# Optimization experiments

Measured on AMD Instinct MI355X. Metric: run time of the kernel, lower is better.

Reference implementation:

```python
"""Two-layer interleaved hybrid backbone block for a diffusion / flow-matching generator over latent tokens.

Inputs:
  x      (BATCH, SEQ, D_MODEL)      noisy latent tokens (flattened grid, row = t // GRID_W, col = t % GRID_W)
  c      (BATCH, D_MODEL)           per-sample conditioning vector (timestep + pooled condition)
  ctx    (BATCH, CTX_LEN, D_MODEL)  context tokens (un-noised prefix of the same trunk)
  c_ctx  (D_MODEL,)                 learned constant modulation vector for context tokens
  plus all learned parameters (stacked per layer / per mixer type).
Output:
  (BATCH, SEQ, D_MODEL) latent stream after DEPTH layers.

Layer i uses token mixer (i mod 2): 0 = windowed GQA with per-head sink logit (banded 128-blocks),
1 = differential attention (swept over 128-query blocks). Every layer is followed by a squared-ReLU MLP.
Post-normalisation with DeepNorm: x <- LayerNorm(alpha * x + gate * sublayer(modulate(x))).
"""
import math
import jax, jax.numpy as jnp
from jax import lax

D_MODEL = 1024
BATCH = 16
SEQ = 2048
DEPTH = 2

GRID_W = 64
CTX_LEN = 256
N_MIXERS = 2
BLOCK = 128
WINDOW = 128
HEAD_DIM = 64
A_HEADS = D_MODEL // HEAD_DIM
A_KV_HEADS = max(1, A_HEADS // 8)
B_HEADS = D_MODEL // (2 * HEAD_DIM)
D_FF = 4 * D_MODEL
N_MOD = 6
ROPE_BASE = 10000.0
LN_EPS = 1e-5
SUBLN_EPS = 1e-5
NEG_INF = -1e30
DEEPNORM_ALPHA = (2 * DEPTH) ** 0.25
DEEPNORM_BETA = (8 * DEPTH) ** -0.25
N_A_LAYERS = (DEPTH + 1) // 2
N_B_LAYERS = DEPTH // 2


def layer_norm(x, g, b):
    x32 = x.astype(jnp.float32)
    mu = jnp.mean(x32, axis=-1, keepdims=True)
    var = jnp.mean(jnp.square(x32 - mu), axis=-1, keepdims=True)
    return ((x32 - mu) * lax.rsqrt(var + LN_EPS) * g + b).astype(x.dtype)


def axial_rope_tables(L):
    rows = L // GRID_W
    row = jnp.repeat(jnp.arange(rows, dtype=jnp.float32), GRID_W)
    col = jnp.tile(jnp.arange(GRID_W, dtype=jnp.float32), rows)
    n_freq = HEAD_DIM // 4
    inv = ROPE_BASE ** (-jnp.arange(n_freq, dtype=jnp.float32) / n_freq)
    ang = jnp.concatenate([row[:, None] * inv, col[:, None] * inv], axis=-1)
    return jnp.cos(ang), jnp.sin(ang)


def apply_rope(x, cos, sin):
    L = x.shape[1]
    shp = (1, L) + (1,) * (x.ndim - 3) + (HEAD_DIM // 2,)
    cs = cos.reshape(shp).astype(x.dtype)
    sn = sin.reshape(shp).astype(x.dtype)
    x1, x2 = jnp.split(x, 2, axis=-1)
    return jnp.concatenate([x1 * cs - x2 * sn, x1 * sn + x2 * cs], axis=-1)


def softmax_with_sink(s, sink):
    m = jnp.maximum(jnp.max(s, axis=-1, keepdims=True), sink)
    p = jnp.exp(s - m)
    return p / (jnp.sum(p, axis=-1, keepdims=True) + jnp.exp(sink - m))


def window_gqa(hx, hc, wq, wk, wv, wo, sink, cos, sin, need_ctx):
    B, L, _ = hx.shape
    C = hc.shape[1]
    G = A_HEADS // A_KV_HEADS
    nb = L // BLOCK
    scale = HEAD_DIM ** -0.5
    q = apply_rope((hx @ wq).reshape(B, L, A_KV_HEADS, G, HEAD_DIM), cos, sin)
    k = apply_rope((hx @ wk).reshape(B, L, A_KV_HEADS, HEAD_DIM), cos, sin)
    v = (hx @ wv).reshape(B, L, A_KV_HEADS, HEAD_DIM)
    kc = (hc @ wk).reshape(B, C, A_KV_HEADS, HEAD_DIM)
    vc = (hc @ wv).reshape(B, C, A_KV_HEADS, HEAD_DIM)
    sink_f = sink.astype(jnp.float32).reshape(A_KV_HEADS, G, 1, 1)
    pad = ((0, 0), (BLOCK, BLOCK), (0, 0), (0, 0))
    kp = jnp.pad(k, pad)
    vp = jnp.pad(v, pad)
    qb = jnp.moveaxis(q.reshape(B, nb, BLOCK, A_KV_HEADS, G, HEAD_DIM), 1, 0)
    qi = jnp.arange(BLOCK)[:, None]
    kj = jnp.arange(3 * BLOCK)[None, :]
    rel = qi + BLOCK - kj

    def block_fn(args):
        n, qblk = args
        kblk = lax.dynamic_slice_in_dim(kp, n * BLOCK, 3 * BLOCK, axis=1)
        vblk = lax.dynamic_slice_in_dim(vp, n * BLOCK, 3 * BLOCK, axis=1)
        kpos = n * BLOCK - BLOCK + kj
        valid = (jnp.abs(rel) <= WINDOW) & (kpos >= 0) & (kpos < L)
        s_lat = jnp.einsum('bqhgd,bkhd->bhgqk', qblk, kblk).astype(jnp.float32) * scale
        s_lat = jnp.where(valid, s_lat, NEG_INF)
        s_ctx = jnp.einsum('bqhgd,bchd->bhgqc', qblk, kc).astype(jnp.float32) * scale
        p = softmax_with_sink(jnp.concatenate([s_lat, s_ctx], axis=-1), sink_f).astype(v.dtype)
        o = jnp.einsum('bhgqk,bkhd->bqhgd', p[..., :3 * BLOCK], vblk)
        return o + jnp.einsum('bhgqc,bchd->bqhgd', p[..., 3 * BLOCK:], vc)

    ob = lax.map(block_fn, (jnp.arange(nb), qb))
    out_x = jnp.moveaxis(ob, 0, 1).reshape(B, L, A_HEADS * HEAD_DIM) @ wo
    out_c = None
    if need_ctx:
        qc = (hc @ wq).reshape(B, C, A_KV_HEADS, G, HEAD_DIM)
        s = jnp.einsum('bqhgd,bkhd->bhgqk', qc, kc).astype(jnp.float32) * scale
        p = softmax_with_sink(s, sink_f).astype(vc.dtype)
        out_c = jnp.einsum('bhgqk,bkhd->bqhgd', p, vc).reshape(B, C, A_HEADS * HEAD_DIM) @ wo
    return out_x, out_c


def diff_attention(hx, hc, wq, wk, wv, wo, lq1, lk1, lq2, lk2, subln_g, lam_init, cos, sin, need_ctx):
    B, L, _ = hx.shape
    C = hc.shape[1]
    H, d = B_HEADS, HEAD_DIM
    nb = L // BLOCK
    scale = d ** -0.5
    q = apply_rope((hx @ wq).reshape(B, L, H, 2, d), cos, sin)
    k = apply_rope((hx @ wk).reshape(B, L, H, 2, d), cos, sin)
    v = (hx @ wv).reshape(B, L, H, 2 * d)
    kc = (hc @ wk).reshape(B, C, H, 2, d)
    vc = (hc @ wv).reshape(B, C, H, 2 * d)
    lam = (jnp.exp(jnp.sum((lq1 * lk1).astype(jnp.float32)))
           - jnp.exp(jnp.sum((lq2 * lk2).astype(jnp.float32))) + lam_init)
    k_all = jnp.concatenate([k, kc], axis=1)
    v_all = jnp.concatenate([v, vc], axis=1)

    def diff_weights(qblk, keys):
        s = jnp.einsum('bqhtd,bkhtd->bhtqk', qblk, keys).astype(jnp.float32) * scale
        p = jax.nn.softmax(s, axis=-1)
        return p[:, :, 0] - lam * p[:, :, 1]

    def block_fn(qblk):
        a = diff_weights(qblk, k_all).astype(v.dtype)
        return jnp.einsum('bhqk,bkhe->bqhe', a, v_all)

    qb = jnp.moveaxis(q.reshape(B, nb, BLOCK, H, 2, d), 1, 0)
    ob = lax.map(block_fn, qb)
    ox = jnp.moveaxis(ob, 0, 1).reshape(B, L, H, 2 * d)

    def head_out(o):
        n = o.shape[1]
        o32 = o.astype(jnp.float32)
        o32 = o32 * lax.rsqrt(jnp.mean(jnp.square(o32), axis=-1, keepdims=True) + SUBLN_EPS)
        o32 = o32 * subln_g * (1.0 - lam_init)
        return o32.astype(o.dtype).reshape(B, n, H * 2 * d) @ wo

    out_x = head_out(ox)
    out_c = None
    if need_ctx:
        qc = (hc @ wq).reshape(B, C, H, 2, d)
        a = diff_weights(qc, kc).astype(vc.dtype)
        out_c = head_out(jnp.einsum('bhqk,bkhe->bqhe', a, vc))
    return out_x, out_c


def sqrelu_mlp(h, w1, w2):
    return jnp.square(jax.nn.relu(h @ w1)) @ w2


def setup_inputs(seed: int = 0) -> dict:
    key = jax.random.key(seed)
    ks = jax.random.split(key, 32)
    D = D_MODEL
    f32 = jnp.float32

    def nrm(k, shape, fan_in, gain=1.0):
        return jax.random.normal(k, shape, f32) * (gain * fan_in ** -0.5)

    def small(k, shape, s):
        return jax.random.normal(k, shape, f32) * s

    return {
        'x': jax.random.normal(ks[0], (BATCH, SEQ, D), f32),
        'c': jax.random.normal(ks[1], (BATCH, D), f32),
        'ctx': jax.random.normal(ks[2], (BATCH, CTX_LEN, D), f32),
        'c_ctx': jax.random.normal(ks[3], (D,), f32),
        'w_ada': nrm(ks[4], (DEPTH, D, N_MOD * D), D, 0.5),
        'b_ada': small(ks[5], (DEPTH, N_MOD * D), 0.02),
        'ln1_g': 1.0 + small(ks[6], (DEPTH, D), 0.05),
        'ln1_b': small(ks[7], (DEPTH, D), 0.02),
        'ln2_g': 1.0 + small(ks[8], (DEPTH, D), 0.05),
        'ln2_b': small(ks[9], (DEPTH, D), 0.02),
        'a_wq': nrm(ks[10], (N_A_LAYERS, D, A_HEADS * HEAD_DIM), D),
        'a_wk': nrm(ks[11], (N_A_LAYERS, D, A_KV_HEADS * HEAD_DIM), D),
        'a_wv': nrm(ks[12], (N_A_LAYERS, D, A_KV_HEADS * HEAD_DIM), D),
        'a_wo': nrm(ks[13], (N_A_LAYERS, A_HEADS * HEAD_DIM, D), A_HEADS * HEAD_DIM, DEEPNORM_BETA),
        'a_sink': small(ks[14], (N_A_LAYERS, A_HEADS), 1.0),
        'b_wq': nrm(ks[15], (N_B_LAYERS, D, B_HEADS * 2 * HEAD_DIM), D),
        'b_wk': nrm(ks[16], (N_B_LAYERS, D, B_HEADS * 2 * HEAD_DIM), D),
        'b_wv': nrm(ks[17], (N_B_LAYERS, D, B_HEADS * 2 * HEAD_DIM), D),
        'b_wo': nrm(ks[18], (N_B_LAYERS, B_HEADS * 2 * HEAD_DIM, D), B_HEADS * 2 * HEAD_DIM, DEEPNORM_BETA),
        'b_lq1': small(ks[19], (N_B_LAYERS, HEAD_DIM), 0.1),
        'b_lk1': small(ks[20], (N_B_LAYERS, HEAD_DIM), 0.1),
        'b_lq2': small(ks[21], (N_B_LAYERS, HEAD_DIM), 0.1),
        'b_lk2': small(ks[22], (N_B_LAYERS, HEAD_DIM), 0.1),
        'b_subln_g': 1.0 + small(ks[23], (N_B_LAYERS, 2 * HEAD_DIM), 0.05),
        'mlp_w1': nrm(ks[24], (DEPTH, D, D_FF), D),
        'mlp_w2': nrm(ks[25], (DEPTH, D_FF, D), D_FF, DEEPNORM_BETA),
    }


def reference(x, c, ctx, c_ctx, w_ada, b_ada, ln1_g, ln1_b, ln2_g, ln2_b,
              a_wq, a_wk, a_wv, a_wo, a_sink,
              b_wq, b_wk, b_wv, b_wo, b_lq1, b_lk1, b_lq2, b_lk2, b_subln_g,
              mlp_w1, mlp_w2):
    L = x.shape[1]
    cos, sin = axial_rope_tables(L)
    alpha = DEEPNORM_ALPHA
    for i in range(DEPTH):
        need_ctx = i < DEPTH - 1
        mod_x = jax.nn.silu(c) @ w_ada[i] + b_ada[i]
        mod_c = jax.nn.silu(c_ctx) @ w_ada[i] + b_ada[i]
        sh1, sc1, g1, sh2, sc2, g2 = jnp.split(mod_x[:, None, :], N_MOD, axis=-1)
        csh1, csc1, cg1, csh2, csc2, cg2 = jnp.split(mod_c, N_MOD, axis=-1)
        hx = x * (1.0 + sc1) + sh1
        hc = ctx * (1.0 + csc1) + csh1
        j = i // N_MIXERS
        if i % N_MIXERS == 0:
            ax, ac = window_gqa(hx, hc, a_wq[j], a_wk[j], a_wv[j], a_wo[j], a_sink[j], cos, sin, need_ctx)
        else:
            lam_init = 0.8 - 0.6 * math.exp(-0.3 * i)
            ax, ac = diff_attention(hx, hc, b_wq[j], b_wk[j], b_wv[j], b_wo[j],
                                    b_lq1[j], b_lk1[j], b_lq2[j], b_lk2[j], b_subln_g[j],
                                    lam_init, cos, sin, need_ctx)
        x = layer_norm(alpha * x + g1 * ax, ln1_g[i], ln1_b[i])
        fx = sqrelu_mlp(x * (1.0 + sc2) + sh2, mlp_w1[i], mlp_w2[i])
        x = layer_norm(alpha * x + g2 * fx, ln2_g[i], ln2_b[i])
        if need_ctx:
            ctx = layer_norm(alpha * ctx + cg1 * ac, ln1_g[i], ln1_b[i])
            fc = sqrelu_mlp(ctx * (1.0 + csc2) + csh2, mlp_w1[i], mlp_w2[i])
            ctx = layer_norm(alpha * ctx + cg2 * fc, ln2_g[i], ln2_b[i])
    return x
```

## Files before the change

### kernel.hip

```cpp
#include <hip/hip_runtime.h>
#include <hip/hip_cooperative_groups.h>
#include <cstdio>
#include <cstdint>
namespace cg = cooperative_groups;

constexpr int NB = 16, SEQ = 2048, CTXL = 256, DM = 1024, FF = 4096;
constexpr int ML = NB * SEQ, MC = NB * CTXL, MT = ML + MC;
constexpr int NMODC = 6 * DM;
constexpr float LOG2E = 1.4426950408889634f;
constexpr float DN_ALPHA = 1.4142135623730951f;
constexpr float LAM_INIT = 0.35550906759096926f;

namespace pg8 {
#define PG8_LAS __attribute__((address_space(3)))
typedef unsigned short bf16_t;
typedef short bf16x8 __attribute__((ext_vector_type(8)));
typedef float f32x4 __attribute__((ext_vector_type(4)));
typedef unsigned u32x4 __attribute__((ext_vector_type(4)));
constexpr int BM = 256, BK = 64, HALF = 128, HTB = HALF * BK * 2  , STAGE_BYTES = 8 * HTB, NXCD = 8, WGM = 8;

__host__ __device__ __forceinline__ int lds_byte(int r, int c) { const int st = (r >> 4) * 2 + (c >> 5), rr = r & 15, cc = c & 31, ob = rr * 64 + cc * 2; return st * 1024 + (ob ^ (((ob >> 9) & 1) << 5)); }
__host__ __device__ __forceinline__ void stage_rc(int b, int& R, int& C) { const int st = b / 1024, sb = b % 1024, swz = sb ^ (((sb >> 9) & 1) << 5); R = (st >> 1) * 16 + swz / 64; C = (st & 1) * 32 + (swz % 64) / 2; }
__host__ __device__ __forceinline__ int perm32(int rho) { const int n = rho >> 4, i = rho & 15; return 8 * (i >> 2) + 4 * n + (i & 3); }

struct Unit { int pm, pn; };
struct Gemm { const bf16_t* A; const bf16_t* Bt; int M, N, K; };

struct StaticOrder {
    int nM, nN, nwg, G, c;
    __host__ __device__ void init(int M, int N, int G_, int c_) { nM = M / BM; nN = N / BM; nwg = nM * nN; G = G_; c = c_; }
    __host__ __device__ bool next(int i, Unit& u) const {
        const long L = (long)i * G + c; if (L >= nwg) return false;
        int wgid = (int)L; { const int q = nwg / NXCD, r = nwg % NXCD, xcd = wgid % NXCD, off = wgid / NXCD; wgid = (xcd < r ? xcd * (q + 1) : r * (q + 1) + (xcd - r) * q) + off; }
        const int nig = WGM * nN, gid = wgid / nig, fm = gid * WGM, gsz = (nM - fm) < WGM ? (nM - fm) : WGM;
        u.pm = fm + ((wgid % nig) % gsz); u.pn = (wgid % nig) / gsz; return true;
    }
    __device__ __forceinline__ void a_ready(const Unit&) const {}
    __device__ __forceinline__ void done(const Unit&) const {}
};

__device__ __forceinline__ unsigned cvt_pk_bf16(float lo, float hi) { unsigned r; asm volatile("v_cvt_pk_bf16_f32 %0, %1, %2" : "=v"(r) : "v"(lo), "v"(hi)); return r; }
typedef float f32x2 __attribute__((ext_vector_type(2)));
typedef unsigned u32x2 __attribute__((ext_vector_type(2)));
struct EpiQKV {
    static constexpr bool PERM = true, AFTER_DRAIN = false;
    bf16_t *Q, *Kb, *Vb; int KW; float qscale;
    __device__ __forceinline__ void operator()(const f32x4 (&acc)[2][2][4][2], const Unit& u, int wr, int wc, int fr, int fq) const {
        const int row0 = u.pm * BM + wr * 64 + fr;
        const bool latent = (u.pm * BM) < ML;
        float invf[4];
#pragma unroll
        for (int e = 0; e < 4; ++e) invf[e] = __builtin_amdgcn_exp2f(-(float)(4 * fq + e) * (13.287712379549449f / 16.0f));
#pragma unroll
        for (int bj = 0; bj < 2; ++bj) {
            const int ctile = u.pn * BM + bj * HALF;
            bf16_t* dst; int ld, cbase; bool rope; float sc;
            if (ctile < DM) { dst = Q; ld = DM; cbase = ctile; rope = true; sc = qscale; }
            else if (ctile < DM + KW) { dst = Kb; ld = KW; cbase = ctile - DM; rope = true; sc = 1.f; }
            else { dst = Vb; ld = KW; cbase = ctile - DM - KW; rope = false; sc = 1.f; }
            rope = rope && latent;
            const int col0 = cbase + wc * 32 + 8 * fq;
#pragma unroll
            for (int ai = 0; ai < 2; ++ai)
#pragma unroll
                for (int m = 0; m < 4; ++m) {
                    const int row = row0 + ai * HALF + m * 16;
                    f32x4 v0 = acc[ai][bj][m][0], v1 = acc[ai][bj][m][1];
                    if (rope) {
                        const int t = row & (SEQ - 1);
                        const float pos = (float)((wc & 1) ? (t & 63) : (t >> 6));
                        f32x4 o0, o1;
#pragma unroll
                        for (int e = 0; e < 4; ++e) { const float ang = pos * invf[e]; const float cs = __cosf(ang), sn = __sinf(ang);
                            o0[e] = v0[e] * cs - v1[e] * sn; o1[e] = v0[e] * sn + v1[e] * cs; }
                        v0 = o0; v1 = o1;
                    }
                    v0 = v0 * sc; v1 = v1 * sc;
                    u32x4 w; w.x = cvt_pk_bf16(v0[0], v0[1]); w.y = cvt_pk_bf16(v0[2], v0[3]); w.z = cvt_pk_bf16(v1[0], v1[1]); w.w = cvt_pk_bf16(v1[2], v1[3]);
                    *(u32x4*)(dst + (size_t)row * ld + col0) = w;
                }
        }
    }
};
struct EpiRelu2 {
    static constexpr bool PERM = true, AFTER_DRAIN = false;
    bf16_t* O; int ldc;
    __device__ __forceinline__ void operator()(const f32x4 (&acc)[2][2][4][2], const Unit& u, int wr, int wc, int fr, int fq) const {
        const int row0 = u.pm * BM + wr * 64 + fr, col0 = u.pn * BM + wc * 32 + 8 * fq;
#pragma unroll
        for (int ai = 0; ai < 2; ++ai)
#pragma unroll
            for (int m = 0; m < 4; ++m) { bf16_t* rowp = O + (size_t)(row0 + ai * HALF + m * 16) * ldc + col0;
#pragma unroll
                for (int bj = 0; bj < 2; ++bj) { f32x4 v0 = acc[ai][bj][m][0], v1 = acc[ai][bj][m][1];
#pragma unroll
                    for (int e = 0; e < 4; ++e) { const float a = fmaxf(v0[e], 0.f), b = fmaxf(v1[e], 0.f); v0[e] = a * a; v1[e] = b * b; }
                    u32x4 w; w.x = cvt_pk_bf16(v0[0], v0[1]); w.y = cvt_pk_bf16(v0[2], v0[3]); w.z = cvt_pk_bf16(v1[0], v1[1]); w.w = cvt_pk_bf16(v1[2], v1[3]);
                    *(u32x4*)(rowp + bj * HALF) = w; } }
    }
};
struct EpiResid {
    static constexpr bool PERM = false, AFTER_DRAIN = false;
    const float *xl, *xc; float *yl, *yc; const float* gate;
    __device__ __forceinline__ void operator()(const f32x4 (&acc)[2][2][4][2], const Unit& u, int wr, int wc, int fr, int fq) const {
        const int prow = u.pm * BM;
        const bool latent = prow < ML;
        const float* xin = latent ? xl + (size_t)prow * DM : xc + (size_t)(prow - ML) * DM;
        float* yout = latent ? yl + (size_t)prow * DM : yc + (size_t)(prow - ML) * DM;
        const float* gp = gate + (size_t)(latent ? (prow >> 11) : 16) * NMODC;
        const int col0 = u.pn * BM + wc * 32 + 4 * fq;
        f32x4 gv[2][2];
#pragma unroll
        for (int bj = 0; bj < 2; ++bj)
#pragma unroll
            for (int n = 0; n < 2; ++n) gv[bj][n] = *(const f32x4*)(gp + col0 + bj * HALF + n * 16);
#pragma unroll
        for (int ai = 0; ai < 2; ++ai)
#pragma unroll
            for (int m = 0; m < 4; ++m) { const size_t off = (size_t)(wr * 64 + fr + ai * HALF + m * 16) * DM + col0;
#pragma unroll
                for (int bj = 0; bj < 2; ++bj)
#pragma unroll
                    for (int n = 0; n < 2; ++n) { const f32x4 xv = *(const f32x4*)(xin + off + bj * HALF + n * 16);
                        *(f32x4*)(yout + off + bj * HALF + n * 16) = xv * DN_ALPHA + gv[bj][n] * acc[ai][bj][m][n]; } }
    }
};


template <class Epi, class Sched, bool ALIGN_EPI = false, bool SP2 = false>
__device__ __forceinline__ void gemm_phase(PG8_LAS unsigned char* lds, const Gemm g, const Sched& S, const Epi& E) {
    int tid_ = threadIdx.x; asm volatile("" : "+v"(tid_));
    const int tid = tid_, wid = __builtin_amdgcn_readfirstlane(tid >> 6), lane = tid & 63, wr = wid >> 2, wc = wid & 3, fr = lane & 15, fq = lane >> 4;
    const int K = g.K, nt = K / BK;
    unsigned voffA[2], voffB[2];
#pragma unroll
    for (int i = 0; i < 2; ++i) { int R, C; stage_rc(tid * 16 + i * 8192, R, C); const int Rb = Epi::PERM ? ((R & ~31) + perm32(R & 31)) : R;
        voffA[i] = (unsigned)(R * K + C) * 2u; voffB[i] = (unsigned)(Rb * K + C) * 2u; }
    const size_t kstep = (size_t)(BK * 2);
    const size_t hstep = (size_t)HALF * K * 2;
    const size_t tstep = 2 * hstep;
    const unsigned ldsw = (unsigned)wid * 1024u;
    const int aoff = lds_byte(wr * 64 + fr, fq * 8), boff = lds_byte(wc * 32 + fr, fq * 8);
#define PG8_SA(b, h) (((b) * 2 + (h)) * HTB)
#define PG8_SB(b, h) ((4 + (b) * 2 + (h)) * HTB)
#define PG8_STAGE(bufoff, gbase, voff) do { _Pragma("unroll") for (int _i = 0; _i < 2; ++_i) \
        __builtin_amdgcn_global_load_lds((const unsigned*)((const char*)(gbase) + (voff)[_i]), (PG8_LAS unsigned*)(lds + (bufoff) + ldsw + _i * 8192), 16, 0, 0); } while (0)
#define PG8_LDA(dst, b, h) do { _Pragma("unroll") for (int m = 0; m < 4; ++m) _Pragma("unroll") for (int k = 0; k < 2; ++k) dst[m][k] = *(const PG8_LAS bf16x8*)(lds + PG8_SA(b, h) + aoff + m * 2048 + k * 1024); } while (0)
#define PG8_LDB(dst, b, h) do { _Pragma("unroll") for (int n = 0; n < 2; ++n) _Pragma("unroll") for (int k = 0; k < 2; ++k) dst[n][k] = *(const PG8_LAS bf16x8*)(lds + PG8_SB(b, h) + boff + n * 2048 + k * 1024); } while (0)
#define PG8_MMA(ai, bj, At, Bt) do { __builtin_amdgcn_s_setprio(1); _Pragma("unroll") for (int m = 0; m < 4; ++m) _Pragma("unroll") for (int n = 0; n < 2; ++n) _Pragma("unroll") for (int k = 0; k < 2; ++k) \
        acc[ai][bj][m][n] = __builtin_amdgcn_mfma_f32_16x16x32_bf16(Bt[n][k], At[m][k], acc[ai][bj][m][n], 0, 0, 0); __builtin_amdgcn_s_setprio(0); } while (0)
#define PG8_WAIT_V(n) asm volatile("s_waitcnt vmcnt(" #n ")" ::: "memory")
#define PG8_WAIT_L(n) asm volatile("s_waitcnt lgkmcnt(" #n ")" ::: "memory")
#define PG8_BAR __builtin_amdgcn_s_barrier()
#define PG8_SCHED __builtin_amdgcn_sched_barrier(0)
    Unit cur, nxt; int ui = 0;
    if (!S.next(0, cur)) return;
    f32x4 acc[2][2][4][2];
#pragma unroll
    for (int a = 0; a < 2; ++a)
#pragma unroll
        for (int b = 0; b < 2; ++b)
#pragma unroll
            for (int m = 0; m < 4; ++m)
#pragma unroll
                for (int n = 0; n < 2; ++n) acc[a][b][m][n] = (f32x4){0.f, 0.f, 0.f, 0.f};
    bf16x8 At[4][2], B0[2][2], B1[2][2];
    const char* cA = (const char*)g.A + (size_t)cur.pm * tstep; const char* cB = (const char*)g.Bt + (size_t)cur.pn * tstep;
    S.a_ready(cur);
    if constexpr (SP2) {
        PG8_STAGE(PG8_SB(0, 0), cB, voffB); PG8_STAGE(PG8_SB(0, 1), cB + hstep, voffB); PG8_STAGE(PG8_SA(0, 0), cA, voffA); PG8_STAGE(PG8_SA(0, 1), cA + hstep, voffA);
        if (wr == 1) PG8_BAR;
        PG8_WAIT_V(2); PG8_BAR;
        PG8_STAGE(PG8_SB(1, 0), cB + kstep, voffB); PG8_STAGE(PG8_SA(1, 0), cA + kstep, voffA); PG8_STAGE(PG8_SB(1, 1), cB + hstep + kstep, voffB);
        PG8_WAIT_V(6); PG8_BAR;
    } else {
        PG8_STAGE(PG8_SB(0, 0), cB, voffB); PG8_STAGE(PG8_SA(0, 0), cA, voffA); PG8_STAGE(PG8_SB(0, 1), cB + hstep, voffB); PG8_STAGE(PG8_SA(0, 1), cA + hstep, voffA);
        if (wr == 1) PG8_BAR;
        PG8_WAIT_V(4); PG8_BAR;
        PG8_STAGE(PG8_SB(1, 0), cB + kstep, voffB); PG8_STAGE(PG8_SA(1, 0), cA + kstep, voffA); PG8_STAGE(PG8_SB(1, 1), cB + hstep + kstep, voffB);
        PG8_WAIT_V(6); PG8_BAR;
    }
    for (;;) {
        const bool has_next = S.next(ui + 1, nxt);
        const char* nA = has_next ? (const char*)g.A + (size_t)nxt.pm * tstep : cA; const char* nB = has_next ? (const char*)g.Bt + (size_t)nxt.pn * tstep : cB;
        for (int t = 0; t < nt; t += 2) {
            const bool last = (t == nt - 2);
            const char* a1 = cA + (size_t)(t + 1) * kstep;
            const char* a2 = last ? nA : cA + (size_t)(t + 2) * kstep; const char* b2 = last ? nB : cB + (size_t)(t + 2) * kstep;
            const char* a3 = a2 + kstep; const char* b3 = b2 + kstep;
            if (last && has_next) S.a_ready(nxt);
            if constexpr (SP2) {
            PG8_LDB(B0, 0, 0); PG8_LDB(B1, 0, 1); PG8_SCHED; PG8_LDA(At, 0, 0); PG8_STAGE(PG8_SA(1, 1), a1 + hstep, voffA);
            PG8_WAIT_V(8); PG8_WAIT_L(0); PG8_BAR; PG8_MMA(0, 0, At, B0); PG8_MMA(0, 1, At, B1); PG8_BAR; PG8_SCHED;
            PG8_LDA(At, 0, 1); PG8_STAGE(PG8_SB(0, 0), b2, voffB); PG8_STAGE(PG8_SB(0, 1), b2 + hstep, voffB); PG8_STAGE(PG8_SA(0, 0), a2, voffA);
            PG8_WAIT_V(8); PG8_WAIT_L(0); PG8_BAR; PG8_MMA(1, 0, At, B0); PG8_MMA(1, 1, At, B1); PG8_BAR; PG8_SCHED;
            PG8_LDB(B0, 1, 0); PG8_LDB(B1, 1, 1); PG8_SCHED; PG8_LDA(At, 1, 0); PG8_STAGE(PG8_SA(0, 1), a2 + hstep, voffA);
            PG8_WAIT_V(8); PG8_WAIT_L(0); PG8_BAR; PG8_MMA(0, 0, At, B0); PG8_MMA(0, 1, At, B1); PG8_BAR; PG8_SCHED;
            PG8_LDA(At, 1, 1); PG8_STAGE(PG8_SB(1, 0), b3, voffB); PG8_STAGE(PG8_SB(1, 1), b3 + hstep, voffB); PG8_STAGE(PG8_SA(1, 0), a3, voffA);
            PG8_WAIT_V(8); PG8_WAIT_L(0); PG8_BAR; PG8_MMA(1, 0, At, B0); PG8_MMA(1, 1, At, B1); PG8_BAR; PG8_SCHED;
            } else {
            PG8_LDB(B0, 0, 0); PG8_SCHED; PG8_LDA(At, 0, 0); PG8_STAGE(PG8_SA(1, 1), a1 + hstep, voffA);
            PG8_WAIT_L(8); PG8_BAR; PG8_WAIT_L(0); PG8_MMA(0, 0, At, B0); PG8_BAR; PG8_SCHED;
            PG8_LDB(B1, 0, 1); PG8_STAGE(PG8_SB(0, 0), b2, voffB);
            PG8_BAR; PG8_WAIT_L(0); PG8_MMA(0, 1, At, B1); PG8_BAR;
            PG8_LDA(At, 0, 1); PG8_STAGE(PG8_SA(0, 0), a2, voffA);
            PG8_BAR; PG8_WAIT_L(0); PG8_MMA(1, 0, At, B0); PG8_BAR; PG8_SCHED;
            PG8_STAGE(PG8_SB(0, 1), b2 + hstep, voffB);
            PG8_WAIT_V(6); PG8_BAR; PG8_MMA(1, 1, At, B1); PG8_BAR;
            PG8_LDB(B0, 1, 0); PG8_SCHED; PG8_LDA(At, 1, 0); PG8_STAGE(PG8_SA(0, 1), a2 + hstep, voffA);
            PG8_WAIT_L(8); PG8_BAR; PG8_WAIT_L(0); PG8_MMA(0, 0, At, B0); PG8_BAR; PG8_SCHED;
            PG8_LDB(B1, 1, 1); PG8_STAGE(PG8_SB(1, 0), b3, voffB);
            PG8_BAR; PG8_WAIT_L(0); PG8_MMA(0, 1, At, B1); PG8_BAR;
            PG8_LDA(At, 1, 1); PG8_STAGE(PG8_SA(1, 0), a3, voffA);
            PG8_BAR; PG8_WAIT_L(0); PG8_MMA(1, 0, At, B0); PG8_BAR; PG8_SCHED;
            PG8_STAGE(PG8_SB(1, 1), b3 + hstep, voffB);
            PG8_WAIT_V(6); PG8_BAR; PG8_MMA(1, 1, At, B1); PG8_BAR;
            }
        }
        if constexpr (ALIGN_EPI) { if (wr == 0) PG8_BAR; }
        if constexpr (!Epi::AFTER_DRAIN) { E(acc, cur, wr, wc, fr, fq); S.done(cur); }
        if (!has_next) break;
#pragma unroll
        for (int a = 0; a < 2; ++a)
#pragma unroll
            for (int b = 0; b < 2; ++b)
#pragma unroll
                for (int m = 0; m < 4; ++m)
#pragma unroll
                    for (int n = 0; n < 2; ++n) acc[a][b][m][n] = (f32x4){0.f, 0.f, 0.f, 0.f};
        cur = nxt; cA = nA; cB = nB; ++ui;
        if constexpr (ALIGN_EPI) { if (wr == 1) PG8_BAR; }
    }
    PG8_WAIT_V(0);
    if constexpr (!ALIGN_EPI) { if (wr == 0) PG8_BAR; }
    PG8_BAR;
    if constexpr (Epi::AFTER_DRAIN) { E.fused(acc, cur, wr, wc, fr, fq, lds, wid, lane); S.done(cur); }
#undef PG8_SA
#undef PG8_SB
#undef PG8_STAGE
#undef PG8_LDA
#undef PG8_LDB
#undef PG8_MMA
#undef PG8_WAIT_V
#undef PG8_WAIT_L
#undef PG8_BAR
#undef PG8_SCHED
}
}
#define LAS __attribute__((address_space(3)))
typedef unsigned short bf16_t;
typedef short bf16x8 __attribute__((ext_vector_type(8)));
typedef short s16x4 __attribute__((ext_vector_type(4)));
typedef float f32x4 __attribute__((ext_vector_type(4)));
typedef float f32x16 __attribute__((ext_vector_type(16)));
typedef unsigned u32x4 __attribute__((ext_vector_type(4)));
typedef unsigned u32x2 __attribute__((ext_vector_type(2)));
typedef float f32x2_t __attribute__((ext_vector_type(2)));
typedef __bf16 bf16x2_t __attribute__((ext_vector_type(2)));

constexpr size_t MiB = 1u << 20;
constexpr size_t WS_MISC = 0, WS_MOD = 1 * MiB;
constexpr size_t WS_WQKV0 = 2 * MiB, WS_WO0 = 5 * MiB, WS_W10 = 8 * MiB, WS_W20 = 16 * MiB;
constexpr size_t WS_WQKV1 = 24 * MiB, WS_WO1 = 30 * MiB, WS_W11 = 32 * MiB, WS_W21 = 40 * MiB;
constexpr size_t WS_XC = 48 * MiB;
constexpr size_t WS_HB = 64 * MiB;
constexpr size_t WS_Q = 136 * MiB, WS_K = 208 * MiB, WS_V = 280 * MiB, WS_AO = 352 * MiB;
constexpr size_t WS_HMID = 136 * MiB;
constexpr size_t WS_END = 424 * MiB;
constexpr int LDS_BYTES = 147456;

struct Params { const float* in[26]; float* out; unsigned char* ws; };

__device__ __forceinline__ unsigned pk2(float lo, float hi) { f32x2_t v = {lo, hi}; bf16x2_t b = __builtin_convertvector(v, bf16x2_t); return __builtin_bit_cast(unsigned, b); }
__device__ __forceinline__ float wave_sum(float v) {
#pragma unroll
    for (int o = 1; o < 64; o <<= 1) v += __shfl_xor(v, o);
    return v;
}
__device__ __forceinline__ float half_max(float m) { auto rr = __builtin_amdgcn_permlane32_swap(__float_as_uint(m), __float_as_uint(m), false, false); return fmaxf(__uint_as_float(rr[0]), __uint_as_float(rr[1])); }
__device__ __forceinline__ float half_sum(float m) { auto rr = __builtin_amdgcn_permlane32_swap(__float_as_uint(m), __float_as_uint(m), false, false); return __uint_as_float(rr[0]) + __uint_as_float(rr[1]); }
__device__ __forceinline__ s16x4 vtr(LAS const unsigned char* p) { typedef short v4i16_t __attribute__((ext_vector_type(4))); return __builtin_bit_cast(s16x4, __builtin_amdgcn_ds_read_tr16_b64_v4i16((LAS v4i16_t*)p)); }

__device__ __forceinline__ void phase_mods(const Params& P, LAS unsigned char* lds) {
    int tid_ = threadIdx.x; asm volatile("" : "+v"(tid_));
    const int tid = tid_, lane = tid & 63, wave = __builtin_amdgcn_readfirstlane(tid >> 6);
    float* mod = (float*)(P.ws + WS_MOD);
    if (blockIdx.x == gridDim.x - 1 && tid == 0) {
        float s1 = 0.f, s2 = 0.f;
        for (int i = 0; i < 64; ++i) { s1 += P.in[19][i] * P.in[20][i]; s2 += P.in[21][i] * P.in[22][i]; }
        ((float*)(P.ws + WS_MISC))[0] = __expf(s1) - __expf(s2) + LAM_INIT;
    }
    if (blockIdx.x >= 192) return;
    LAS float* S = (LAS float*)lds;
    LAS float* red = (LAS float*)(lds + 17 * 1024 * 4);
    for (int i = tid; i < 17 * 1024; i += 512) { const int r = i >> 10, k = i & 1023; const float v = r < 16 ? P.in[1][r * 1024 + k] : P.in[3][k]; S[i] = v / (1.f + __expf(-v)); }
    __syncthreads();
    for (int u = blockIdx.x; u < 192; u += gridDim.x) {
        const int l = u / 96, g = u % 96, n = g * 64 + lane;
        const float* W = P.in[4] + (size_t)l * DM * NMODC + n;
        float acc[17];
#pragma unroll
        for (int r = 0; r < 17; ++r) acc[r] = 0.f;
        const int k0 = wave * 128;
#pragma unroll 2
        for (int k = k0; k < k0 + 128; k += 4) {
            const float w0 = W[(size_t)k * NMODC], w1 = W[(size_t)(k + 1) * NMODC], w2 = W[(size_t)(k + 2) * NMODC], w3 = W[(size_t)(k + 3) * NMODC];
#pragma unroll
            for (int r = 0; r < 17; ++r) { const f32x4 s = *(const LAS f32x4*)(S + r * 1024 + k); acc[r] += (w0 * s.x + w1 * s.y) + (w2 * s.z + w3 * s.w); }
        }
#pragma unroll
        for (int r = 0; r < 17; ++r) red[(wave * 17 + r) * 64 + lane] = acc[r];
        __syncthreads();
        for (int idx = tid; idx < 17 * 64; idx += 512) { const int r = idx >> 6, ln = idx & 63; float s = 0.f;
#pragma unroll
            for (int w = 0; w < 8; ++w) s += red[(w * 17 + r) * 64 + ln];
            const int nn = g * 64 + ln; mod[(size_t)(l * 17 + r) * NMODC + nn] = s + P.in[5][l * NMODC + nn]; }
        __syncthreads();
    }
}
__device__ __forceinline__ unsigned f2bf(float f) { unsigned u = __builtin_bit_cast(unsigned, f); return (u + 0x7fffu + ((u >> 16) & 1u)) >> 16; }
__device__ __forceinline__ unsigned pk2i(float lo, float hi) { return f2bf(lo) | (f2bf(hi) << 16); }
__device__ __forceinline__ void transpose_item(const float* W, int K, int N, bf16_t* WT, int row_off, bool perm, LAS float* scr, int item, int lane) {
    const int nblk = N / 32, kb = item / nblk, nb = item % nblk, k0 = 64 * kb, n0 = 32 * nb;
    int sp = n0 + (lane & 31);
    if (perm) { const int p = sp & 63; sp = (sp & ~63) + 16 * (p >> 5) + 4 * ((p >> 3) & 3) + (p & 3) + 32 * ((p >> 2) & 1); }
#pragma unroll 8
    for (int i = 0; i < 32; ++i) { const int kk = 2 * i + (lane >> 5); scr[kk * 33 + (lane & 31)] = W[(size_t)(k0 + kk) * N + sp]; }
    asm volatile("s_waitcnt lgkmcnt(0)" ::: "memory");
    const int c = lane & 7;
#pragma unroll
    for (int j = 0; j < 4; ++j) { const int n = (lane >> 3) + 8 * j; const LAS float* s = scr + (8 * c) * 33 + n;
        u32x4 o; o.x = pk2i(s[0 * 33], s[1 * 33]); o.y = pk2i(s[2 * 33], s[3 * 33]); o.z = pk2i(s[4 * 33], s[5 * 33]); o.w = pk2i(s[6 * 33], s[7 * 33]);
        *(u32x4*)(WT + (size_t)(row_off + n0 + n) * K + k0 + 8 * c) = o; }
    asm volatile("s_waitcnt lgkmcnt(0)" ::: "memory");
}
__device__ __forceinline__ void phase_weights(const Params& P, LAS unsigned char* lds) {
    int tid_ = threadIdx.x; asm volatile("" : "+v"(tid_));
    const int lane = tid_ & 63, wave = __builtin_amdgcn_readfirstlane(tid_ >> 6);
    LAS float* scr = (LAS float*)(lds + wave * 16384);
    const int gw = blockIdx.x * 8 + wave, NGW = gridDim.x * 8;
    unsigned char* ws = P.ws;
    constexpr int I_DD = 16 * 32, I_DK0 = 16 * 4, I_1 = 16 * 128, I_2 = 64 * 32;
    constexpr int NITEMS = (I_DD + 2 * I_DK0 + I_DD + I_1 + I_2) + (4 * I_DD + I_1 + I_2);
    for (int it = gw; it < NITEMS; it += NGW) {
        int r = it;
#define TR_ITEM(cnt, W, K, N, WT, roff, perm) if (r < (cnt)) { transpose_item((W), (K), (N), (bf16_t*)(ws + (WT)), (roff), (perm), scr, r, lane); continue; } r -= (cnt);
        TR_ITEM(I_DD,  P.in[10], DM, DM,  WS_WQKV0, 0, true)
        TR_ITEM(I_DK0, P.in[11], DM, 128, WS_WQKV0, DM, true)
        TR_ITEM(I_DK0, P.in[12], DM, 128, WS_WQKV0, DM + 128, false)
        TR_ITEM(I_DD,  P.in[13], DM, DM,  WS_WO0, 0, false)
        TR_ITEM(I_1,   P.in[24], DM, FF,  WS_W10, 0, false)
        TR_ITEM(I_2,   P.in[25], FF, DM,  WS_W20, 0, false)
        TR_ITEM(I_DD,  P.in[15], DM, DM,  WS_WQKV1, 0, true)
        TR_ITEM(I_DD,  P.in[16], DM, DM,  WS_WQKV1, DM, true)
        TR_ITEM(I_DD,  P.in[17], DM, DM,  WS_WQKV1, 2 * DM, false)
        TR_ITEM(I_DD,  P.in[18], DM, DM,  WS_WO1, 0, false)
        TR_ITEM(I_1,   P.in[24] + (size_t)DM * FF, DM, FF, WS_W11, 0, false)
        TR_ITEM(I_2,   P.in[25] + (size_t)FF * DM, FF, DM, WS_W21, 0, false)
#undef TR_ITEM
    }
}
template <bool DO_LN>
__device__ __forceinline__ void row_phase(int nrows, const float* srcL, const float* srcC, float* dstL, float* dstC, const float* lng, const float* lnb,
                                          const float* modl  , int sh_chunk, int sc_chunk, bf16_t* HB) {
    int tid_ = threadIdx.x; asm volatile("" : "+v"(tid_));
    const int lane = tid_ & 63, wave = __builtin_amdgcn_readfirstlane(tid_ >> 6);
    const int gw = blockIdx.x * 8 + wave, NGW = gridDim.x * 8;
    for (int row = gw; row < nrows; row += NGW) {
        const bool latent = row < ML;
        const size_t roff = latent ? (size_t)row * DM : (size_t)(row - ML) * DM;
        const f32x4* xr = (const f32x4*)((latent ? srcL : srcC) + roff) + lane;
        f32x4 v[4];
#pragma unroll
        for (int j = 0; j < 4; ++j) v[j] = xr[64 * j];
        if (DO_LN) {
            float s = 0.f;
#pragma unroll
            for (int j = 0; j < 4; ++j) s += (v[j].x + v[j].y) + (v[j].z + v[j].w);
            const float mean = wave_sum(s) * (1.f / DM); float s2 = 0.f;
#pragma unroll
            for (int j = 0; j < 4; ++j) { v[j] = v[j] - mean; s2 += (v[j].x * v[j].x + v[j].y * v[j].y) + (v[j].z * v[j].z + v[j].w * v[j].w); }
            const float rstd = 1.f / sqrtf(wave_sum(s2) * (1.f / DM) + 1e-5f);
            f32x4* yr = (f32x4*)((latent ? dstL : dstC) + roff) + lane;
#pragma unroll
            for (int j = 0; j < 4; ++j) { const f32x4 g = ((const f32x4*)lng)[lane + 64 * j], b = ((const f32x4*)lnb)[lane + 64 * j]; v[j] = v[j] * rstd * g + b; yr[64 * j] = v[j]; }
        }
        if (HB) {
            const float* mrow = modl + (size_t)(latent ? (row >> 11) : 16) * NMODC;
            u32x2* hr = (u32x2*)(HB + (size_t)row * DM) + lane;
#pragma unroll
            for (int j = 0; j < 4; ++j) { const f32x4 sh = ((const f32x4*)(mrow + sh_chunk * DM))[lane + 64 * j], sc = ((const f32x4*)(mrow + sc_chunk * DM))[lane + 64 * j];
                const f32x4 h = v[j] * (sc + 1.0f) + sh; u32x2 w; w.x = pk2(h.x, h.y); w.y = pk2(h.z, h.w); hr[64 * j] = w; }
        }
    }
}
#define MFMA32(a, b, c) __builtin_amdgcn_mfma_f32_32x32x16_bf16((a), (b), (c), 0, 0, 0)
template <int ND>
__device__ __forceinline__ void softmax_tile(f32x16& p0, f32x16& p1, float& m, float& l, f32x16 (&o)[ND], bf16x8 (&pb)[2][2]) {
    float mx = fmaxf(p0[0], p1[0]);
#pragma unroll
    for (int i = 1; i < 16; ++i) mx = fmaxf(mx, fmaxf(p0[i], p1[i]));
    mx = half_max(mx);
    const float mnew = fmaxf(m, mx);
    const float alpha = __builtin_amdgcn_exp2f(m - mnew);
    m = mnew;
    float rs = 0.f;
#pragma unroll
    for (int i = 0; i < 16; ++i) { p0[i] = __builtin_amdgcn_exp2f(p0[i] - mnew); p1[i] = __builtin_amdgcn_exp2f(p1[i] - mnew); rs += p0[i] + p1[i]; }
    l = l * alpha + rs;
#pragma unroll
    for (int d = 0; d < ND; ++d) o[d] = o[d] * alpha;
#pragma unroll
    for (int s = 0; s < 2; ++s) {
        u32x4 w0, w1;
        w0.x = pk2(p0[8 * s + 0], p0[8 * s + 1]); w0.y = pk2(p0[8 * s + 2], p0[8 * s + 3]); w0.z = pk2(p0[8 * s + 4], p0[8 * s + 5]); w0.w = pk2(p0[8 * s + 6], p0[8 * s + 7]);
        w1.x = pk2(p1[8 * s + 0], p1[8 * s + 1]); w1.y = pk2(p1[8 * s + 2], p1[8 * s + 3]); w1.z = pk2(p1[8 * s + 4], p1[8 * s + 5]); w1.w = pk2(p1[8 * s + 6], p1[8 * s + 7]);
        pb[0][s] = __builtin_bit_cast(bf16x8, w0); pb[1][s] = __builtin_bit_cast(bf16x8, w1);
    }
}
template <int ND, int VS>
__device__ __forceinline__ void pv_tile(f32x16 (&o)[ND], const bf16x8 (&pb)[2][2], LAS const unsigned char* vb, int voff) {
#pragma unroll
    for (int kt = 0; kt < 2; ++kt)
#pragma unroll
        for (int s = 0; s < 2; ++s)
#pragma unroll
            for (int d0 = 0; d0 < ND; ++d0) {
                LAS const unsigned char* a = vb + voff + (kt * 32 + s * 16) * VS + d0 * 64;
                const s16x4 lo = vtr(a), hi4 = vtr(a + 8 * VS);
                const bf16x8 vf = {lo[0], lo[1], lo[2], lo[3], hi4[0], hi4[1], hi4[2], hi4[3]};
                o[d0] = MFMA32(vf, pb[kt][s], o[d0]);
            }
}

__device__ __forceinline__ void attn_window_phase(const Params& P, LAS unsigned char* lds) {
    constexpr int KS = 144, VS = 192, STAGE = 64 * KS + 64 * VS;
    int tid_ = threadIdx.x; asm volatile("" : "+v"(tid_));
    const int tid = tid_, lane = tid & 63, wave = __builtin_amdgcn_readfirstlane(tid >> 6), r = lane & 31, hi = lane >> 5;
    const bf16_t* Q = (const bf16_t*)(P.ws + WS_Q); const bf16_t* Kg = (const bf16_t*)(P.ws + WS_K); const bf16_t* Vg = (const bf16_t*)(P.ws + WS_V);
    bf16_t* AO = (bf16_t*)(P.ws + WS_AO);
    const int voff = (4 * hi + ((lane & 15) >> 2)) * VS + (16 * ((lane >> 4) & 1) + 4 * (lane & 3)) * 2;
    const int lkey = tid >> 3, lch = tid & 7;
    for (int u = blockIdx.x; u < 2304; u += gridDim.x) {
        int b, hk, sb; bool isctx;
        if (u < 2048) { const int c = u & 255, i = u >> 8; b = i * 2 + (c & 1); hk = (c >> 1) & 1; sb = c >> 2; isctx = false; }
        else { const int c = u - 2048; b = c & 15; hk = (c >> 4) & 1; sb = c >> 5; isctx = true; }
        const int q0 = sb * 32;
        const int qrow0 = isctx ? ML + b * CTXL + q0 : b * SEQ + q0;
        int klo = 0, nlat = 0;
        if (!isctx) { klo = (q0 - 128 > 0 ? q0 - 128 : 0) & ~63; int khi = (q0 + 160 + 63) & ~63; if (khi > SEQ) khi = SEQ; nlat = (khi - klo) >> 6; }
        const int nt = nlat + 4;
        const int h = hk * 8 + wave;
        bf16x8 qf[4];
        { const bf16_t* qp = Q + (size_t)(qrow0 + r) * DM + h * 64 + 8 * hi;
#pragma unroll
          for (int d0 = 0; d0 < 4; ++d0) qf[d0] = *(const bf16x8*)(qp + d0 * 16); }
        float m = P.in[14][h] * LOG2E, l = hi ? 0.f : 1.f;
        f32x16 o[2];
#pragma unroll
        for (int d = 0; d < 2; ++d)
#pragma unroll
            for (int i = 0; i < 16; ++i) o[d][i] = 0.f;
        u32x4 kreg, vreg;
#define TILE_ROW0(t) ((t) < nlat ? b * SEQ + klo + (t) * 64 : ML + b * CTXL + ((t) - nlat) * 64)
#define LOAD_TILE0(t) do { const size_t go = (size_t)(TILE_ROW0(t) + lkey) * 128 + hk * 64 + lch * 8; kreg = *(const u32x4*)(Kg + go); vreg = *(const u32x4*)(Vg + go); } while (0)
#define STORE_TILE0(st) do { *(LAS u32x4*)((st) + lkey * KS + lch * 16) = kreg; *(LAS u32x4*)((st) + 64 * KS + lkey * VS + lch * 16) = vreg; } while (0)
        LOAD_TILE0(0); STORE_TILE0(lds); __syncthreads();
        for (int t = 0; t < nt; ++t) {
            LAS unsigned char* st = lds + (t & 1) * STAGE;
            if (t + 1 < nt) LOAD_TILE0(t + 1);
            f32x16 p0, p1;
#pragma unroll
            for (int i = 0; i < 16; ++i) { p0[i] = 0.f; p1[i] = 0.f; }
#pragma unroll
            for (int d0 = 0; d0 < 4; ++d0) {
                const bf16x8 k0 = *(const LAS bf16x8*)(st + r * KS + d0 * 32 + hi * 16), k1 = *(const LAS bf16x8*)(st + (32 + r) * KS + d0 * 32 + hi * 16);
                p0 = MFMA32(k0, qf[d0], p0); p1 = MFMA32(k1, qf[d0], p1);
            }
            if (t < nlat) {
                const int dbase = klo + t * 64 + 4 * hi - (q0 + r);
#pragma unroll
                for (int i = 0; i < 16; ++i) { const int d = dbase + (i & 3) + 8 * (i >> 2);
                    if (d > 128 || d < -128) p0[i] = -1e30f;
                    if (d + 32 > 128 || d + 32 < -128) p1[i] = -1e30f; }
            }
            bf16x8 pb[2][2];
            softmax_tile<2>(p0, p1, m, l, o, pb);
            pv_tile<2, VS>(o, pb, st + 64 * KS, voff);
            if (t + 1 < nt) STORE_TILE0(lds + ((t + 1) & 1) * STAGE);
            __syncthreads();
        }
#undef TILE_ROW0
#undef LOAD_TILE0
#undef STORE_TILE0
        const float inv = 1.f / half_sum(l);
        bf16_t* op = AO + (size_t)(qrow0 + r) * DM + h * 64 + 4 * hi;
#pragma unroll
        for (int d0 = 0; d0 < 2; ++d0)
#pragma unroll
            for (int tq = 0; tq < 4; ++tq) { u32x2 w; w.x = pk2(o[d0][4 * tq] * inv, o[d0][4 * tq + 1] * inv); w.y = pk2(o[d0][4 * tq + 2] * inv, o[d0][4 * tq + 3] * inv);
                *(u32x2*)(op + d0 * 32 + 8 * tq) = w; }
    }
}

__device__ __forceinline__ void attn_diff_phase(const Params& P, LAS unsigned char* lds) {
    constexpr int KS = 272, VS = 320, STAGE = 64 * KS + 64 * VS;
    int tid_ = threadIdx.x; asm volatile("" : "+v"(tid_));
    const int tid = tid_, lane = tid & 63, wave = __builtin_amdgcn_readfirstlane(tid >> 6), r = lane & 31, hi = lane >> 5;
    const int tmap = wave >> 2, sq = wave & 3;
    const bf16_t* Q = (const bf16_t*)(P.ws + WS_Q); const bf16_t* Kg = (const bf16_t*)(P.ws + WS_K); const bf16_t* Vg = (const bf16_t*)(P.ws + WS_V);
    bf16_t* AO = (bf16_t*)(P.ws + WS_AO);
    const float lam = ((const float*)(P.ws + WS_MISC))[0];
    const float* subg = P.in[23];
    const int voff = (4 * hi + ((lane & 15) >> 2)) * VS + (16 * ((lane >> 4) & 1) + 4 * (lane & 3)) * 2;
    const int lkey = tid >> 4, lch = tid & 15;
    LAS float* xch = (LAS float*)lds;
    for (int u = blockIdx.x; u < 2048; u += gridDim.x) {
        const int c = u & 255, i = u >> 8; const int h = c & 7, qb = (c >> 3) & 15, b = i * 2 + (c >> 7);
        const int qrow0 = b * SEQ + qb * 128 + sq * 32;
        bf16x8 qf[4];
        { const bf16_t* qp = Q + (size_t)(qrow0 + r) * DM + (h * 2 + tmap) * 64 + 8 * hi;
#pragma unroll
          for (int d0 = 0; d0 < 4; ++d0) qf[d0] = *(const bf16x8*)(qp + d0 * 16); }
        float m = -1e30f, l = 0.f;
        f32x16 o[4];
#pragma unroll
        for (int d = 0; d < 4; ++d)
#pragma unroll
            for (int i2 = 0; i2 < 16; ++i2) o[d][i2] = 0.f;
        u32x4 kreg[2], vreg[2];
#define TILE_ROW1(t) ((t) < 32 ? b * SEQ + (t) * 64 : ML + b * CTXL + ((t) - 32) * 64)
#define LOAD_TILE1(t) do { const size_t go = (size_t)(TILE_ROW1(t) + lkey) * DM + h * 128 + lch * 8; kreg[0] = *(const u32x4*)(Kg + go); vreg[0] = *(const u32x4*)(Vg + go); \
                           kreg[1] = *(const u32x4*)(Kg + go + 32 * DM); vreg[1] = *(const u32x4*)(Vg + go + 32 * DM); } while (0)
#define STORE_TILE1(st) do { *(LAS u32x4*)((st) + lkey * KS + lch * 16) = kreg[0]; *(LAS u32x4*)((st) + (lkey + 32) * KS + lch * 16) = kreg[1]; \
                             *(LAS u32x4*)((st) + 64 * KS + lkey * VS + lch * 16) = vreg[0]; *(LAS u32x4*)((st) + 64 * KS + (lkey + 32) * VS + lch * 16) = vreg[1]; } while (0)
        LOAD_TILE1(0); STORE_TILE1(lds); __syncthreads();
        for (int t = 0; t < 36; ++t) {
            LAS unsigned char* st = lds + (t & 1) * STAGE;
            if (t + 1 < 36) LOAD_TILE1(t + 1);
            f32x16 p0, p1;
#pragma unroll
            for (int i2 = 0; i2 < 16; ++i2) { p0[i2] = 0.f; p1[i2] = 0.f; }
#pragma unroll
            for (int d0 = 0; d0 < 4; ++d0) {
                const bf16x8 k0 = *(const LAS bf16x8*)(st + r * KS + tmap * 128 + d0 * 32 + hi * 16), k1 = *(const LAS bf16x8*)(st + (32 + r) * KS + tmap * 128 + d0 * 32 + hi * 16);
                p0 = MFMA32(k0, qf[d0], p0); p1 = MFMA32(k1, qf[d0], p1);
            }
            bf16x8 pb[2][2];
            softmax_tile<4>(p0, p1, m, l, o, pb);
            pv_tile<4, VS>(o, pb, st + 64 * KS, voff);
            if (t + 1 < 36) STORE_TILE1(lds + ((t + 1) & 1) * STAGE);
            __syncthreads();
        }
#undef TILE_ROW1
#undef LOAD_TILE1
#undef STORE_TILE1
        const float inv = (tmap ? lam : 1.f) / half_sum(l);
        if (tmap == 1) {
#pragma unroll
            for (int d0 = 0; d0 < 4; ++d0)
#pragma unroll
                for (int i2 = 0; i2 < 16; ++i2) xch[(sq * 64 + d0 * 16 + i2) * 64 + lane] = o[d0][i2] * inv;
        }
        __syncthreads();
        if (tmap == 0) {
            float ss = 0.f;
#pragma unroll
            for (int d0 = 0; d0 < 4; ++d0)
#pragma unroll
                for (int i2 = 0; i2 < 16; ++i2) { const float v = o[d0][i2] * inv - xch[(sq * 64 + d0 * 16 + i2) * 64 + lane]; o[d0][i2] = v; ss += v * v; }
            ss = half_sum(ss);
            const float rs = (1.f - LAM_INIT) / sqrtf(ss * (1.f / 128.f) + 1e-5f);
            bf16_t* op = AO + (size_t)(qrow0 + r) * DM + h * 128 + 4 * hi;
#pragma unroll
            for (int d0 = 0; d0 < 4; ++d0)
#pragma unroll
                for (int tq = 0; tq < 4; ++tq) { const f32x4 g = *(const f32x4*)(subg + d0 * 32 + 8 * tq + 4 * hi);
                    u32x2 w; w.x = pk2(o[d0][4 * tq] * rs * g.x, o[d0][4 * tq + 1] * rs * g.y); w.y = pk2(o[d0][4 * tq + 2] * rs * g.z, o[d0][4 * tq + 3] * rs * g.w);
                    *(u32x2*)(op + d0 * 32 + 8 * tq) = w; }
        }
        __syncthreads();
    }
}
__global__ void __launch_bounds__(512) fwd_megakernel(Params P) {
    extern __shared__ __attribute__((aligned(16))) unsigned char lds_raw[];
    LAS unsigned char* lds = (LAS unsigned char*)lds_raw;
    cg::grid_group grid = cg::this_grid();
    unsigned char* ws = P.ws;
    float* mod = (float*)(ws + WS_MOD);
    float* XC = (float*)(ws + WS_XC);
    bf16_t* HB = (bf16_t*)(ws + WS_HB);
    bf16_t* Qb = (bf16_t*)(ws + WS_Q); bf16_t* Kb = (bf16_t*)(ws + WS_K); bf16_t* Vb = (bf16_t*)(ws + WS_V); bf16_t* AO = (bf16_t*)(ws + WS_AO);
    bf16_t* HM = (bf16_t*)(ws + WS_HMID);
    const int G = gridDim.x, bid = blockIdx.x;

    phase_mods(P, lds);
    __syncthreads();
    phase_weights(P, lds);
    grid.sync();
    row_phase<false>(MT, P.in[0], P.in[2], nullptr, nullptr, nullptr, nullptr, mod, 0, 1, HB);
    grid.sync();

    for (int layer = 0; layer < 2; ++layer) {
        const int Mrows = layer == 0 ? MT : ML;
        const float* modl = mod + (size_t)layer * 17 * NMODC;
        {
            const int KW = layer == 0 ? 128 : DM;
            pg8::Gemm g{HB, (const bf16_t*)(ws + (layer == 0 ? WS_WQKV0 : WS_WQKV1)), MT, DM + 2 * KW, DM};
            pg8::StaticOrder S; S.init(g.M, g.N, G, bid);
            pg8::EpiQKV E{Qb, Kb, Vb, KW, 0.125f * LOG2E};
            pg8::gemm_phase<pg8::EpiQKV, pg8::StaticOrder, true, true>(lds, g, S, E);
        }
        grid.sync();
        if (layer == 0) attn_window_phase(P, lds); else attn_diff_phase(P, lds);
        grid.sync();
        {
            pg8::Gemm g{AO, (const bf16_t*)(ws + (layer == 0 ? WS_WO0 : WS_WO1)), Mrows, DM, DM};
            pg8::StaticOrder S; S.init(g.M, g.N, G, bid);
            pg8::EpiResid E{layer == 0 ? P.in[0] : P.out, layer == 0 ? P.in[2] : XC, P.out, XC, modl + 2 * DM};
            pg8::gemm_phase<pg8::EpiResid, pg8::StaticOrder, true, true>(lds, g, S, E);
        }
        grid.sync();
        row_phase<true>(Mrows, P.out, XC, P.out, XC, P.in[6] + layer * DM, P.in[7] + layer * DM, modl, 3, 4, HB);
        grid.sync();
        {
            pg8::Gemm g{HB, (const bf16_t*)(ws + (layer == 0 ? WS_W10 : WS_W11)), Mrows, FF, DM};
            pg8::StaticOrder S; S.init(g.M, g.N, G, bid);
            pg8::EpiRelu2 E{HM, FF};
            pg8::gemm_phase<pg8::EpiRelu2, pg8::StaticOrder, true, true>(lds, g, S, E);
        }
        grid.sync();
        {
            pg8::Gemm g{HM, (const bf16_t*)(ws + (layer == 0 ? WS_W20 : WS_W21)), Mrows, DM, FF};
            pg8::StaticOrder S; S.init(g.M, g.N, G, bid);
            pg8::EpiResid E{P.out, XC, P.out, XC, modl + 5 * DM};
            pg8::gemm_phase<pg8::EpiResid, pg8::StaticOrder, true, true>(lds, g, S, E);
        }
        grid.sync();
        row_phase<true>(Mrows, P.out, XC, P.out, XC, P.in[8] + layer * DM, P.in[9] + layer * DM, modl + 17 * NMODC, 0, 1, layer == 0 ? HB : nullptr);
        if (layer == 0) grid.sync();
    }
}

extern "C" void kernel_launch(void* const* d_in, const int* in_sizes, int n_in, void* d_out, int out_size, void* d_ws, size_t ws_size, hipStream_t stream) {
    static int grid_blocks = 0;
    if (grid_blocks == 0) {
        if (n_in != 26 || out_size != ML * DM || ws_size < WS_END) { fprintf(stderr, "kernel_launch: unexpected shapes (n_in %d out %d ws %zu)\n", n_in, out_size, ws_size); grid_blocks = -1; return; }
        int dev = 0, cus = 0, per_cu = 0;
        hipGetDevice(&dev);
        hipDeviceGetAttribute(&cus, hipDeviceAttributeMultiprocessorCount, dev);
        hipFuncSetAttribute((const void*)fwd_megakernel, hipFuncAttributeMaxDynamicSharedMemorySize, LDS_BYTES);
        hipOccupancyMaxActiveBlocksPerMultiprocessor(&per_cu, (const void*)fwd_megakernel, 512, LDS_BYTES);
        if (per_cu < 1) { fprintf(stderr, "kernel_launch: occupancy query reports %d blocks per CU\n", per_cu); per_cu = 1; }
        grid_blocks = cus * per_cu;
        (void)hipGetLastError();
    }
    if (grid_blocks < 0) return;
    Params p{};
    for (int i = 0; i < 26; ++i) p.in[i] = (const float*)d_in[i];
    p.out = (float*)d_out; p.ws = (unsigned char*)d_ws;
    void* args[] = {&p};
    hipError_t e = hipLaunchCooperativeKernel((const void*)fwd_megakernel, dim3(grid_blocks), dim3(512), args, LDS_BYTES, stream);
    if (e != hipSuccess) fprintf(stderr, "cooperative launch failed: %s (grid %d)\n", hipGetErrorString(e), grid_blocks);
}
```

Before: 3.399 ms.

## Replace cooperative grid.sync with hierarchical per-XCD atomic barrier

Replaces the cooperative-groups grid.sync calls between megakernel phases with a custom two-level barrier. Blocks first gather on a per-XCD counter, then one leader per XCD arrives at a top-level counter, so fewer atomics contend on a single address. It adds spin loops with sleep, a timeout escape, and extra state in LDS and the workspace. A timeout could silently skip synchronisation, and correctness depends on the fence placement being right.

After: 3.064 ms. 9.9% less time.

```diff
diff --git a/kernel.hip b/kernel.hip
--- a/kernel.hip
+++ b/kernel.hip
@@ -270,6 +270,76 @@
 constexpr int LDS_BYTES = 147456;
 
 struct Params { const float* in[26]; float* out; unsigned char* ws; };
+constexpr size_t WS_BAR = 65536;
+constexpr int LDS_BARST = 131072 + 64;
+#define XB_TMO      128
+#define XB_XCNT(j)  (256  + 64 * (j))
+#define XB_XSUB(j)  (1280 + 64 * (j))
+#define XB_XGEN(j)  (2304 + 64 * (j))
+#define XB_TOP      3328
+#define XB_TOPGEN   3392
+#define XCD_BAR_WORDS 3456
+#define XB_SPIN_CAP (1u << 18)
+
+__device__ __forceinline__ unsigned xb_ld(unsigned* p)              { return __hip_atomic_load(p, __ATOMIC_RELAXED, __HIP_MEMORY_SCOPE_AGENT); }
+__device__ __forceinline__ unsigned xb_add(unsigned* p, unsigned v) { return __hip_atomic_fetch_add(p, v, __ATOMIC_RELAXED, __HIP_MEMORY_SCOPE_AGENT); }
+__device__ __forceinline__ unsigned xb_xcc_id() { return (unsigned)__builtin_amdgcn_s_getreg((3 << 11) | 20) & 0xFu; }
+#define XB_SPIN(cond, bar) do { unsigned _sp = 0; while (cond) { __builtin_amdgcn_s_sleep(1); \
+    if ((++_sp & 255u) == 0u) { if (xb_ld(&(bar)[XB_TMO])) break; if (_sp > XB_SPIN_CAP) { atomicAdd(&(bar)[XB_TMO], 1u); break; } } } } while (0)
+
+struct XcdBarrier {
+    unsigned* bar; unsigned x;
+    volatile LAS unsigned* st;
+};
+
+__device__ __forceinline__ XcdBarrier xcd_barrier_post(unsigned* bar, volatile LAS unsigned* st) {
+    XcdBarrier b; b.bar = bar; b.x = xb_xcc_id(); b.st = st;
+    if (threadIdx.x == 0) (void)xb_add(&bar[XB_XCNT(b.x)], 1u);
+    return b;
+}
+__device__ __forceinline__ void xcd_barrier_complete(unsigned* bar, unsigned x, unsigned& nloc, unsigned& nx) {
+    const unsigned G = gridDim.x * gridDim.y * gridDim.z;
+    unsigned sum, cnt, mine, sp = 0u;
+    for (;;) {
+        sum = 0u; cnt = 0u; mine = 0u;
+#pragma unroll
+        for (unsigned j = 0; j < 16; ++j) { const unsigned c = xb_ld(&bar[XB_XCNT(j)]); sum += c; cnt += (c > 0u) ? 1u : 0u; mine = (j == x) ? c : mine; }
+        if (sum == G) break;
+        __builtin_amdgcn_s_sleep(1);
+        if ((++sp & 255u) == 0u) { if (xb_ld(&bar[XB_TMO])) break; if (sp > XB_SPIN_CAP) { atomicAdd(&bar[XB_TMO], 1u); break; } }
+    }
+    nloc = mine > 0u ? mine : 1u; nx = cnt > 0u ? cnt : 1u;
+}
+
+__device__ __forceinline__ void xcd_barrier(const XcdBarrier& b) {
+    asm volatile("s_waitcnt vmcnt(0)" ::: "memory");
+    __syncthreads();
+    if (threadIdx.x == 0) {
+        unsigned* bar = b.bar;
+        __builtin_amdgcn_s_waitcnt(0);
+        unsigned nloc = b.st[0], nx = b.st[1];
+        if (nloc == 0u) { xcd_barrier_complete(bar, b.x, nloc, nx); b.st[0] = nloc; b.st[1] = nx; }
+        const unsigned old = xb_add(&bar[XB_XSUB(b.x)], 1u);
+        const unsigned gen = old / nloc;
+        if (old + 1u == (gen + 1u) * nloc) {
+            __builtin_amdgcn_fence(__ATOMIC_RELEASE, "agent");
+            asm volatile("s_waitcnt vmcnt(0)" ::: "memory");
+            const unsigned og = xb_add(&bar[XB_TOP], 1u);
+            const unsigned tg = og / nx;
+            if (og + 1u == (tg + 1u) * nx) xb_add(&bar[XB_TOPGEN], 1u);
+            else XB_SPIN(xb_ld(&bar[XB_TOPGEN]) == tg, bar);
+            __builtin_amdgcn_fence(__ATOMIC_ACQUIRE, "agent");
+            xb_add(&bar[XB_XGEN(b.x)], 1u);
+            asm volatile("s_waitcnt vmcnt(0)" ::: "memory");
+        } else {
+            XB_SPIN(xb_ld(&bar[XB_XGEN(b.x)]) == gen, bar);
+            __builtin_amdgcn_fence(__ATOMIC_ACQUIRE, "agent");
+            asm volatile("s_waitcnt vmcnt(0)" ::: "memory");
+        }
+    }
+    __syncthreads();
+}
+
 
 __device__ __forceinline__ unsigned pk2(float lo, float hi) { f32x2_t v = {lo, hi}; bf16x2_t b = __builtin_convertvector(v, bf16x2_t); return __builtin_bit_cast(unsigned, b); }
 __device__ __forceinline__ float wave_sum(float v) {
@@ -594,12 +664,17 @@
     bf16_t* HM = (bf16_t*)(ws + WS_HMID);
     const int G = gridDim.x, bid = blockIdx.x;
 
+    unsigned* barw = (unsigned*)(ws + WS_BAR);
+    if (bid == 0) for (int i = threadIdx.x; i < XCD_BAR_WORDS; i += 512) barw[i] = 0u;
+    if (threadIdx.x < 2) ((LAS unsigned*)(lds + LDS_BARST))[threadIdx.x] = 0u;
     phase_mods(P, lds);
     __syncthreads();
     phase_weights(P, lds);
     grid.sync();
+    const XcdBarrier bar = xcd_barrier_post(barw, (volatile LAS unsigned*)(lds + LDS_BARST));
+#define GRID_SYNC() xcd_barrier(bar)
     row_phase<false>(MT, P.in[0], P.in[2], nullptr, nullptr, nullptr, nullptr, mod, 0, 1, HB);
-    grid.sync();
+    GRID_SYNC();
 
     for (int layer = 0; layer < 2; ++layer) {
         const int Mrows = layer == 0 ? MT : ML;
@@ -611,34 +686,34 @@
             pg8::EpiQKV E{Qb, Kb, Vb, KW, 0.125f * LOG2E};
             pg8::gemm_phase<pg8::EpiQKV, pg8::StaticOrder, true, true>(lds, g, S, E);
         }
-        grid.sync();
+        GRID_SYNC();
         if (layer == 0) attn_window_phase(P, lds); else attn_diff_phase(P, lds);
-        grid.sync();
+        GRID_SYNC();
         {
             pg8::Gemm g{AO, (const bf16_t*)(ws + (layer == 0 ? WS_WO0 : WS_WO1)), Mrows, DM, DM};
             pg8::StaticOrder S; S.init(g.M, g.N, G, bid);
             pg8::EpiResid E{layer == 0 ? P.in[0] : P.out, layer == 0 ? P.in[2] : XC, P.out, XC, modl + 2 * DM};
             pg8::gemm_phase<pg8::EpiResid, pg8::StaticOrder, true, true>(lds, g, S, E);
         }
-        grid.sync();
+        GRID_SYNC();
         row_phase<true>(Mrows, P.out, XC, P.out, XC, P.in[6] + layer * DM, P.in[7] + layer * DM, modl, 3, 4, HB);
-        grid.sync();
+        GRID_SYNC();
         {
             pg8::Gemm g{HB, (const bf16_t*)(ws + (layer == 0 ? WS_W10 : WS_W11)), Mrows, FF, DM};
             pg8::StaticOrder S; S.init(g.M, g.N, G, bid);
             pg8::EpiRelu2 E{HM, FF};
             pg8::gemm_phase<pg8::EpiRelu2, pg8::StaticOrder, true, true>(lds, g, S, E);
         }
-        grid.sync();
+        GRID_SYNC();
         {
             pg8::Gemm g{HM, (const bf16_t*)(ws + (layer == 0 ? WS_W20 : WS_W21)), Mrows, DM, FF};
             pg8::StaticOrder S; S.init(g.M, g.N, G, bid);
             pg8::EpiResid E{P.out, XC, P.out, XC, modl + 5 * DM};
             pg8::gemm_phase<pg8::EpiResid, pg8::StaticOrder, true, true>(lds, g, S, E);
         }
-        grid.sync();
+        GRID_SYNC();
         row_phase<true>(Mrows, P.out, XC, P.out, XC, P.in[8] + layer * DM, P.in[9] + layer * DM, modl + 17 * NMODC, 0, 1, layer == 0 ? HB : nullptr);
-        if (layer == 0) grid.sync();
+        if (layer == 0) GRID_SYNC();
     }
 }
 
```
